# Performance work log

Measured on AMD Instinct MI355X. Metric: run time of the kernel, lower is better.

Reference implementation:

```python
"""One layer of a hybrid bidirectional encoder trunk, applied to two request groups with shared weights.

Inputs:  x_prompt (BATCH, SEQ, D_MODEL), x_sample (DEC_BATCH, DEC_SEQ, D_MODEL), per-layer weights stacked on a leading DEPTH axis.
Outputs: (y_prompt (BATCH, SEQ, D_MODEL), y_sample (DEC_BATCH, DEC_SEQ, D_MODEL)).

Layer: h = RMSNorm_pre(x); one combined projection h @ w_in gives q/k/v/SiLU-gate for mixer A (dilated sliding-window
attention, 3 (window, dilation) head groups, ALiBi, groups combined by softmax denominators), q/k/v/SiLU-gate for mixer B
(2-D neighbourhood attention over a GRID_W-wide token grid with learned 2-D relative bias) and two per-channel merge gates.
Each branch output is multiplied by its SiLU gate, projected to D_MODEL, merged by sigmoid gates, projected once more,
post-RMSNormed and added to the residual.
"""
import math
import jax, jax.numpy as jnp
from jax import lax
import numpy as np

D_MODEL = 1024
BATCH = 16
SEQ = 2048
DEPTH = 1
DEC_BATCH = 32
DEC_SEQ = 2048

HEAD_DIM = 64
DIL_PATTERNS = ((128, 1), (512, 4), (2048, 16))
N_GROUPS_A = 3
HEADS_PER_GROUP_A = 6
N_HEADS_A = N_GROUPS_A * HEADS_PER_GROUP_A
WIDTH_A = N_HEADS_A * HEAD_DIM
DA_QBLOCK = 64
N_HEADS_B = 14
WIDTH_B = N_HEADS_B * HEAD_DIM
GRID_W = 64
NA_KH = 8
NA_KW = 16
NA_QCB = 16
IN_COLS = 4 * WIDTH_A + 4 * WIDTH_B + 2 * D_MODEL
SPLIT_POINTS = (WIDTH_A, 2 * WIDTH_A, 3 * WIDTH_A, 4 * WIDTH_A,
                4 * WIDTH_A + WIDTH_B, 4 * WIDTH_A + 2 * WIDTH_B, 4 * WIDTH_A + 3 * WIDTH_B, 4 * WIDTH_A + 4 * WIDTH_B,
                4 * WIDTH_A + 4 * WIDTH_B + D_MODEL)
RMS_EPS = 1e-6
NEG_INF = -1e30


def rms_norm(x, g):
    xf = x.astype(jnp.float32)
    y = xf * lax.rsqrt(jnp.mean(xf * xf, axis=-1, keepdims=True) + RMS_EPS)
    return (y * g.astype(jnp.float32)).astype(x.dtype)


def alibi_slopes():
    return jnp.asarray((2.0 ** (-8.0 * np.arange(1, N_HEADS_A + 1) / N_HEADS_A)).astype(np.float32))


def dilated_window_attention(q, k, v, window, dilation, slopes):
    """Bidirectional dilated sliding window: query t attends t + j*dilation, |j| <= (window/2)/dilation.
    q, k, v: (b, t, h, e); slopes: (h,). Returns outputs (b, t, h, e) and log-denominators (b, t, h)."""
    b, t, h, e = q.shape
    d = dilation
    L = t // d
    half = (window // 2) // d
    qblk = math.gcd(L, DA_QBLOCK)
    nb = L // qblk
    kl = qblk + 2 * half
    qs = q.reshape(b, nb, qblk, d, h, e)
    pad = ((0, 0), (half, half), (0, 0), (0, 0), (0, 0))
    kp = jnp.pad(k.reshape(b, L, d, h, e), pad)
    vp = jnp.pad(v.reshape(b, L, d, h, e), pad)
    kidx = np.arange(nb)[:, None] * qblk + np.arange(kl)[None, :]
    kb = kp[:, kidx]
    vb = vp[:, kidx]
    s = jnp.einsum('bnqrhe,bnkrhe->bnrhqk', qs, kb, preferred_element_type=jnp.float32) * (e ** -0.5)
    off = np.arange(kl)[None, :] - half - np.arange(qblk)[:, None]
    kpos = kidx - half
    valid = (np.abs(off) <= half)[None] & ((kpos >= 0) & (kpos < L))[:, None, :]
    dist = (np.abs(off) * d).astype(np.float32)
    s = s - slopes[:, None, None] * dist
    s = jnp.where(valid[None, :, None, None], s, NEG_INF)
    lse = jax.nn.logsumexp(s, axis=-1)
    p = jnp.exp(s - lse[..., None])
    o = jnp.einsum('bnrhqk,bnkrhe->bnqrhe', p.astype(v.dtype), vb).reshape(b, t, h, e)
    lse = lse.transpose(0, 1, 4, 2, 3).reshape(b, t, h)
    return o, lse


def neighbourhood_attention(q, k, v, rpb):
    """2-D neighbourhood attention on a (ROWS, GRID_W) grid; window min(NA_KH, ROWS) x NA_KW clamped inside the grid.
    q, k, v: (b, t, h, e); rpb: (h, 2*NA_KH-1, 2*NA_KW-1). Returns (b, t, h, e)."""
    b, t, h, e = q.shape
    rows = t // GRID_W
    kh = min(NA_KH, rows)
    kw = NA_KW
    slab = NA_QCB + kw
    ncb = GRID_W // NA_QCB
    r = np.arange(rows)
    rs = np.clip(r - kh // 2, 0, rows - kh)
    key_rows = rs[:, None] + np.arange(kh)[None, :]
    c0 = np.arange(ncb) * NA_QCB
    s0 = np.clip(c0 - kw // 2, 0, GRID_W - slab)
    key_cols = s0[:, None] + np.arange(slab)[None, :]
    nk = kh * slab
    idx = (key_rows[:, None, :, None] * GRID_W + key_cols[None, :, None, :]).reshape(rows, ncb, nk)
    qcol = c0[:, None] + np.arange(NA_QCB)[None, :]
    cs = np.clip(qcol - kw // 2, 0, GRID_W - kw)
    col_valid = (key_cols[:, None, :] >= cs[:, :, None]) & (key_cols[:, None, :] < cs[:, :, None] + kw)
    valid = np.broadcast_to(col_valid[:, :, None, :], (ncb, NA_QCB, kh, slab)).reshape(ncb, NA_QCB, nk)
    dr = key_rows - r[:, None] + NA_KH - 1
    dc = np.clip(key_cols[:, None, :] - qcol[:, :, None], -(kw - 1), kw - 1) + kw - 1
    bias = rpb[:, dr[:, None, None, :, None], dc[None, :, :, None, :]]
    bias = bias.astype(jnp.float32).reshape(h, rows, ncb, NA_QCB, nk).transpose(1, 2, 0, 3, 4)
    qb = q.reshape(b, rows, ncb, NA_QCB, h, e)
    kb = k[:, idx]
    vb = v[:, idx]
    s = jnp.einsum('brcqhe,brckhe->brchqk', qb, kb, preferred_element_type=jnp.float32) * (e ** -0.5)
    s = s + bias[None]
    s = jnp.where(valid[None, None, :, None, :, :], s, NEG_INF)
    p = jax.nn.softmax(s, axis=-1)
    return jnp.einsum('brchqk,brckhe->brcqhe', p.astype(v.dtype), vb).reshape(b, t, h, e)


def encoder_layer(x, norm_pre, w_in, b_gate, rpb, w_proj_a, w_proj_b, w_out, norm_post):
    b, t, _ = x.shape
    hn = rms_norm(x, norm_pre)
    proj = hn @ w_in
    qa, ka, va, za, qb, kb, vb, zb, ga, gb = jnp.split(proj, SPLIT_POINTS, axis=-1)
    qa = qa.reshape(b, t, N_HEADS_A, HEAD_DIM)
    ka = ka.reshape(b, t, N_HEADS_A, HEAD_DIM)
    va = va.reshape(b, t, N_HEADS_A, HEAD_DIM)
    slopes = alibi_slopes()
    outs, lses = [], []
    for g, (window, dilation) in enumerate(DIL_PATTERNS):
        sl = slice(g * HEADS_PER_GROUP_A, (g + 1) * HEADS_PER_GROUP_A)
        o, lse = dilated_window_attention(qa[:, :, sl], ka[:, :, sl], va[:, :, sl], window, dilation,
                                          slopes[g::N_GROUPS_A])
        outs.append(o)
        lses.append(lse)
    alpha = jax.nn.softmax(jnp.stack(lses, axis=0), axis=0)
    oa = jnp.concatenate([o * alpha[g][..., None].astype(o.dtype) for g, o in enumerate(outs)], axis=2)
    ya = (oa.reshape(b, t, WIDTH_A) * jax.nn.silu(za)) @ w_proj_a
    ob = neighbourhood_attention(qb.reshape(b, t, N_HEADS_B, HEAD_DIM), kb.reshape(b, t, N_HEADS_B, HEAD_DIM),
                                 vb.reshape(b, t, N_HEADS_B, HEAD_DIM), rpb)
    yb = (ob.reshape(b, t, WIDTH_B) * jax.nn.silu(zb)) @ w_proj_b
    merged = jax.nn.sigmoid(ga + b_gate[0]) * ya + jax.nn.sigmoid(gb + b_gate[1]) * yb
    out = merged @ w_out
    return x + rms_norm(out, norm_post)


def setup_inputs(seed: int = 0) -> dict:
    key = jax.random.key(seed)
    ks = jax.random.split(key, 10)
    f32 = jnp.float32
    return {
        "x_prompt": jax.random.normal(ks[0], (BATCH, SEQ, D_MODEL), f32),
        "x_sample": jax.random.normal(ks[1], (DEC_BATCH, DEC_SEQ, D_MODEL), f32),
        "norm_pre": 1.0 + 0.1 * jax.random.normal(ks[2], (DEPTH, D_MODEL), f32),
        "w_in": jax.random.normal(ks[3], (DEPTH, D_MODEL, IN_COLS), f32) * D_MODEL ** -0.5,
        "b_gate": 0.1 * jax.random.normal(ks[4], (DEPTH, 2, D_MODEL), f32),
        "rpb": 0.1 * jax.random.normal(ks[5], (DEPTH, N_HEADS_B, 2 * NA_KH - 1, 2 * NA_KW - 1), f32),
        "w_proj_a": jax.random.normal(ks[6], (DEPTH, WIDTH_A, D_MODEL), f32) * WIDTH_A ** -0.5,
        "w_proj_b": jax.random.normal(ks[7], (DEPTH, WIDTH_B, D_MODEL), f32) * WIDTH_B ** -0.5,
        "w_out": jax.random.normal(ks[8], (DEPTH, D_MODEL, D_MODEL), f32) * D_MODEL ** -0.5,
        "norm_post": 1.0 + 0.1 * jax.random.normal(ks[9], (DEPTH, D_MODEL), f32),
    }


def reference(x_prompt, x_sample, norm_pre, w_in, b_gate, rpb, w_proj_a, w_proj_b, w_out, norm_post):
    y_prompt = x_prompt
    y_sample = x_sample
    for l in range(DEPTH):
        y_prompt = encoder_layer(y_prompt, norm_pre[l], w_in[l], b_gate[l], rpb[l], w_proj_a[l], w_proj_b[l],
                                 w_out[l], norm_post[l])
        y_sample = encoder_layer(y_sample, norm_pre[l], w_in[l], b_gate[l], rpb[l], w_proj_a[l], w_proj_b[l],
                                 w_out[l], norm_post[l])
    return (y_prompt, y_sample)
```

## Files before the change

### kernel.hip

```cpp
#include <hip/hip_runtime.h>
#include <hip/hip_cooperative_groups.h>
#include <cstdio>
#include <cstdint>
namespace cg = cooperative_groups;

constexpr int DM = 1024, SEQ = 2048, NSEQ = 48, MTOT = NSEQ * SEQ;
constexpr int SLAB_SEQ = 16, MS = SLAB_SEQ * SEQ, NSLAB = NSEQ / SLAB_SEQ;
constexpr int WA = 1152, WB = 896, INC = 10240, GW = WA + WB;
constexpr int C_QA = 0, C_KA = 1152, C_VA = 2304, C_ZA = 3456, C_QB = 4608, C_KB = 5504, C_VB = 6400, C_ZB = 7296, C_GA = 8192, C_GB = 9216;
constexpr int NHA = 18, NHB = 14;
constexpr float LOG2E = 1.4426950408889634f;
constexpr float QSCALE = 0.125f * LOG2E;
constexpr float RMS_EPS = 1e-6f;

namespace pg8 {
#define PG8_LAS __attribute__((address_space(3)))
typedef unsigned short bf16_t;
typedef short bf16x8 __attribute__((ext_vector_type(8)));
typedef float f32x4 __attribute__((ext_vector_type(4)));
typedef unsigned u32x4 __attribute__((ext_vector_type(4)));
constexpr int BM = 256, BK = 64, HALF = 128, HTB = HALF * BK * 2, STAGE_BYTES = 8 * HTB, NXCD = 8, WGM = 8;

__host__ __device__ __forceinline__ int lds_byte(int r, int c) { const int st = (r >> 4) * 2 + (c >> 5), rr = r & 15, cc = c & 31, ob = rr * 64 + cc * 2; return st * 1024 + (ob ^ (((ob >> 9) & 1) << 5)); }
__host__ __device__ __forceinline__ void stage_rc(int b, int& R, int& C) { const int st = b / 1024, sb = b % 1024, swz = sb ^ (((sb >> 9) & 1) << 5); R = (st >> 1) * 16 + swz / 64; C = (st & 1) * 32 + (swz % 64) / 2; }
// ... 211 lines not shown
__device__ __forceinline__ float wave_sum(float v) {
#pragma unroll
    for (int o = 1; o < 64; o <<= 1) v += __shfl_xor(v, o);
    return v;
}

__device__ __forceinline__ void p0_transpose_item(const float* W, int K, int N, bf16* WT, int ldt, int koff, bool win, LAS float* scr, int item, int lane) {
    const int nblk = N / 32, kb = item / nblk, nb = item % nblk, k0 = 64 * kb, n0 = 32 * nb;
    const float sc = (win && ((n0 < C_KA) || (n0 >= C_QB && n0 < C_KB))) ? QSCALE : 1.0f;
#pragma unroll 8
    for (int i = 0; i < 32; ++i) { const int kk = 2 * i + (lane >> 5); scr[kk * 33 + (lane & 31)] = W[(size_t)(k0 + kk) * N + n0 + (lane & 31)] * sc; }
    LDS_WAIT(); asm volatile("" ::: "memory");
    const int c = lane & 7;
#pragma unroll
    for (int j = 0; j < 4; ++j) { const int n = (lane >> 3) + 8 * j; const LAS float* s = scr + (8 * c) * 33 + n;
        v4u o; o.x = pk2(s[0 * 33], s[1 * 33]); o.y = pk2(s[2 * 33], s[3 * 33]); o.z = pk2(s[4 * 33], s[5 * 33]); o.w = pk2(s[6 * 33], s[7 * 33]);
        *(v4u*)(WT + (size_t)(n0 + n) * ldt + koff + k0 + 8 * c) = o; }
    LDS_WAIT(); asm volatile("" ::: "memory");
}
__device__ __forceinline__ void rms_row_to_bf16(const float* xrow, const float* g, bf16* orow, int lane) {
    const f32x4* xr = (const f32x4*)xrow + lane; const f32x4* gr = (const f32x4*)g + lane;
    f32x4 v[4]; float s = 0.f;
#pragma unroll
    for (int j = 0; j < 4; ++j) { v[j] = xr[64 * j]; s += (v[j].x * v[j].x + v[j].y * v[j].y) + (v[j].z * v[j].z + v[j].w * v[j].w); }
    const float rstd = 1.f / sqrtf(wave_sum(s) * (1.f / DM) + RMS_EPS);
    unsigned long long* o8 = (unsigned long long*)orow + lane;
#pragma unroll
    for (int j = 0; j < 4; ++j) { const f32x4 gg = gr[64 * j];
        o8[64 * j] = (unsigned long long)pk2(v[j].x * rstd * gg.x, v[j].y * rstd * gg.y) | ((unsigned long long)pk2(v[j].z * rstd * gg.z, v[j].w * rstd * gg.w) << 32); }
}

__device__ __forceinline__ void ld_row64(const bf16* p, float (&f)[64]) {
#pragma unroll
    for (int c = 0; c < 8; ++c) { const v4u w = *(const v4u*)(p + 8 * c);
        f[8 * c + 0] = bflo(w.x); f[8 * c + 1] = bfhi(w.x); f[8 * c + 2] = bflo(w.y); f[8 * c + 3] = bfhi(w.y);
        f[8 * c + 4] = bflo(w.z); f[8 * c + 5] = bfhi(w.z); f[8 * c + 6] = bflo(w.w); f[8 * c + 7] = bfhi(w.w); }
}
__device__ __forceinline__ float dot_row64(const bf16* p, const float (&q)[64]) {
    float s0 = 0.f, s1 = 0.f;
#pragma unroll
    for (int c = 0; c < 8; ++c) { const v4u w = *(const v4u*)(p + 8 * c);
        s0 += q[8 * c + 0] * bflo(w.x); s1 += q[8 * c + 1] * bfhi(w.x); s0 += q[8 * c + 2] * bflo(w.y); s1 += q[8 * c + 3] * bfhi(w.y);
        s0 += q[8 * c + 4] * bflo(w.z); s1 += q[8 * c + 5] * bfhi(w.z); s0 += q[8 * c + 6] * bflo(w.w); s1 += q[8 * c + 7] * bfhi(w.w); }
    return s0 + s1;
}
__device__ __forceinline__ void axpy_row64(const bf16* p, float a, float (&o)[64]) {
#pragma unroll
    for (int c = 0; c < 8; ++c) { const v4u w = *(const v4u*)(p + 8 * c);
        o[8 * c + 0] += a * bflo(w.x); o[8 * c + 1] += a * bfhi(w.x); o[8 * c + 2] += a * bflo(w.y); o[8 * c + 3] += a * bfhi(w.y);
        o[8 * c + 4] += a * bflo(w.z); o[8 * c + 5] += a * bfhi(w.z); o[8 * c + 6] += a * bflo(w.w); o[8 * c + 7] += a * bfhi(w.w); }
}
__device__ __forceinline__ float siluf_(float x) { return x * __builtin_amdgcn_rcpf(1.0f + __builtin_amdgcn_exp2f(-x * LOG2E)); }

__device__ __forceinline__ void naive_attn_a(const bf16* P, bf16* G, float* LSE, long gtid, long nthr) {
    for (long idx = gtid; idx < (long)MS * NHA; idx += nthr) {
        const int hA = (int)(idx / MS), row = (int)(idx % MS), g = hA / 6, j = hA % 6;
        const int d = (g == 0) ? 1 : (g == 1 ? 4 : 16), L = SEQ / d;
        const int sb = row / SEQ, t = row % SEQ, mq = t / d, r = t % d;
        const float slope = exp2f(-8.0f * (float)(g + 3 * j + 1) / 18.0f) * LOG2E * (float)d;
        float q[64], o[64];
        ld_row64(P + (size_t)row * INC + C_QA + hA * 64, q);
#pragma unroll
        for (int e = 0; e < 64; ++e) o[e] = 0.f;
        float m = -1e30f, l = 0.f;
        const int lo = mq - 64 < 0 ? 0 : mq - 64, hi = mq + 64 > L - 1 ? L - 1 : mq + 64;
        for (int mk = lo; mk <= hi; ++mk) {
            const size_t krow = (size_t)(sb * SEQ + mk * d + r);
            const int off = mk > mq ? mk - mq : mq - mk;
            const float s = dot_row64(P + krow * INC + C_KA + hA * 64, q) - slope * (float)off;
            const float mn = fmaxf(m, s), cr = __builtin_amdgcn_exp2f(m - mn), p = __builtin_amdgcn_exp2f(s - mn);
            l = l * cr + p; m = mn;
#pragma unroll
            for (int e = 0; e < 64; ++e) o[e] *= cr;
            axpy_row64(P + krow * INC + C_VA + hA * 64, p, o);
        }
        const float rl = 1.0f / l;
        bf16* op = G + (size_t)row * GW + hA * 64;
#pragma unroll
        for (int c = 0; c < 8; ++c) { v4u w; w.x = pk2(o[8 * c] * rl, o[8 * c + 1] * rl); w.y = pk2(o[8 * c + 2] * rl, o[8 * c + 3] * rl); w.z = pk2(o[8 * c + 4] * rl, o[8 * c + 5] * rl); w.w = pk2(o[8 * c + 6] * rl, o[8 * c + 7] * rl); *(v4u*)(op + 8 * c) = w; }
        LSE[(size_t)row * NHA + hA] = m + log2f(l);
    }
}
__device__ __forceinline__ void naive_attn_b(const bf16* P, bf16* G, const float* rpb, long gtid, long nthr) {
    for (long idx = gtid; idx < (long)MS * NHB; idx += nthr) {
        const int h = (int)(idx / MS), row = (int)(idx % MS);
        const int sb = row / SEQ, t = row % SEQ, r = t / 64, c = t % 64;
        const int rs = r - 4 < 0 ? 0 : (r - 4 > 24 ? 24 : r - 4), cs = c - 8 < 0 ? 0 : (c - 8 > 48 ? 48 : c - 8);
        float q[64], o[64];
        ld_row64(P + (size_t)row * INC + C_QB + h * 64, q);
#pragma unroll
        for (int e = 0; e < 64; ++e) o[e] = 0.f;
        float m = -1e30f, l = 0.f;
        for (int kk = 0; kk < 128; ++kk) {
            const int kr = rs + (kk >> 4), kc = cs + (kk & 15);
            const size_t krow = (size_t)(sb * SEQ + kr * 64 + kc);
            const float bias = rpb[(h * 15 + (kr - r + 7)) * 31 + (kc - c + 15)] * LOG2E;
            const float s = dot_row64(P + krow * INC + C_KB + h * 64, q) + bias;
            const float mn = fmaxf(m, s), cr = __builtin_amdgcn_exp2f(m - mn), p = __builtin_amdgcn_exp2f(s - mn);
            l = l * cr + p; m = mn;
#pragma unroll
            for (int e = 0; e < 64; ++e) o[e] *= cr;
            axpy_row64(P + krow * INC + C_VB + h * 64, p, o);
        }
        const float rl = 1.0f / l;
        float z[64]; ld_row64(P + (size_t)row * INC + C_ZB + h * 64, z);
        bf16* op = G + (size_t)row * GW + WA + h * 64;
#pragma unroll
        for (int cc = 0; cc < 8; ++cc) { v4u w;
            w.x = pk2(o[8 * cc] * rl * siluf_(z[8 * cc]), o[8 * cc + 1] * rl * siluf_(z[8 * cc + 1])); w.y = pk2(o[8 * cc + 2] * rl * siluf_(z[8 * cc + 2]), o[8 * cc + 3] * rl * siluf_(z[8 * cc + 3]));
            w.z = pk2(o[8 * cc + 4] * rl * siluf_(z[8 * cc + 4]), o[8 * cc + 5] * rl * siluf_(z[8 * cc + 5])); w.w = pk2(o[8 * cc + 6] * rl * siluf_(z[8 * cc + 6]), o[8 * cc + 7] * rl * siluf_(z[8 * cc + 7]));
            *(v4u*)(op + 8 * cc) = w; }
    }
}
__device__ __forceinline__ void combine_a(const bf16* P, bf16* G, const float* LSE, long gtid, long nthr) {
    for (long idx = gtid; idx < (long)MS * NHA * 8; idx += nthr) {
        const int c8 = (int)(idx & 7), hA = (int)((idx >> 3) % NHA), row = (int)((idx >> 3) / NHA), j = hA % 6;
        const float l0 = LSE[(size_t)row * NHA + j], l1 = LSE[(size_t)row * NHA + 6 + j], l2 = LSE[(size_t)row * NHA + 12 + j], lm = fmaxf(l0, fmaxf(l1, l2));
        const float e0 = __builtin_amdgcn_exp2f(l0 - lm), e1 = __builtin_amdgcn_exp2f(l1 - lm), e2 = __builtin_amdgcn_exp2f(l2 - lm);
        const float mine = hA < 6 ? e0 : (hA < 12 ? e1 : e2), alpha = mine / (e0 + e1 + e2);
        bf16* gp = G + (size_t)row * GW + hA * 64 + c8 * 8; const v4u o = *(const v4u*)gp, z = *(const v4u*)(P + (size_t)row * INC + C_ZA + hA * 64 + c8 * 8);
        v4u w; w.x = pk2(bflo(o.x) * alpha * siluf_(bflo(z.x)), bfhi(o.x) * alpha * siluf_(bfhi(z.x))); w.y = pk2(bflo(o.y) * alpha * siluf_(bflo(z.y)), bfhi(o.y) * alpha * siluf_(bfhi(z.y)));
        w.z = pk2(bflo(o.z) * alpha * siluf_(bflo(z.z)), bfhi(o.z) * alpha * siluf_(bfhi(z.z))); w.w = pk2(bflo(o.w) * alpha * siluf_(bflo(z.w)), bfhi(o.w) * alpha * siluf_(bfhi(z.w)));
        *(v4u*)gp = w;
    }
}


typedef short bf16x8v __attribute__((ext_vector_type(8)));
typedef float f32x16 __attribute__((ext_vector_type(16)));
typedef short s16x4 __attribute__((ext_vector_type(4)));
constexpr int ATT_VSLOT = 0, ATT_RPB = 65536, ATT_LSE = ATT_RPB + 26112, ATT_ITEM = ATT_LSE + 6144;
constexpr int NA_UNITS = SLAB_SEQ * 6 * 4;
constexpr int NB_ITEMS = SLAB_SEQ * NHB * 8;
__device__ __forceinline__ s16x4 vtr(LAS const char* p) { return __builtin_bit_cast(s16x4, __builtin_amdgcn_ds_read_tr16_b64_v4i16((LAS s16x4*)p)); }
__device__ __forceinline__ unsigned cvtpk(float lo, float hi) { unsigned r; asm volatile("v_cvt_pk_bf16_f32 %0, %1, %2" : "=v"(r) : "v"(lo), "v"(hi)); return r; }
__device__ __forceinline__ int clampi(int v, int lo, int hi) { return v < lo ? lo : (v > hi ? hi : v); }

__device__ __forceinline__ f32x16 qk_tile(const bf16x8v (&kf)[4], const bf16x8v (&qf)[4]) {
    f32x16 sT;
#pragma unroll
    for (int e = 0; e < 16; ++e) sT[e] = 0.f;
#pragma unroll
    for (int s4 = 0; s4 < 4; ++s4) sT = __builtin_amdgcn_mfma_f32_32x32x16_bf16(kf[s4], qf[s4], sT, 0, 0, 0);
    return sT;
}
__device__ __forceinline__ void softmax_pv(f32x16& sT, f32x16 (&oT)[2], float& m, float& l, LAS const char* vtrb) {
    float tm = fmaxf(fmaxf(sT[0], sT[1]), fmaxf(sT[2], sT[3]));
#pragma unroll
    for (int e = 4; e < 16; e += 4) tm = fmaxf(tm, fmaxf(fmaxf(sT[e], sT[e + 1]), fmaxf(sT[e + 2], sT[e + 3])));
    tm = fmaxf(tm, __shfl_xor(tm, 32));
    const float mn = fmaxf(m, tm), cr = __builtin_amdgcn_exp2f(m - mn); m = mn;
    float ps = 0.f;
#pragma unroll
    for (int e = 0; e < 16; ++e) { sT[e] = __builtin_amdgcn_exp2f(sT[e] - mn); ps += sT[e]; }
    l = l * cr + ps;
#pragma unroll
    for (int e = 0; e < 16; ++e) { oT[0][e] *= cr; oT[1][e] *= cr; }
    bf16x8v pf[2];
#pragma unroll
    for (int s2 = 0; s2 < 2; ++s2) { v4u w; w.x = cvtpk(sT[8 * s2 + 0], sT[8 * s2 + 1]); w.y = cvtpk(sT[8 * s2 + 2], sT[8 * s2 + 3]); w.z = cvtpk(sT[8 * s2 + 4], sT[8 * s2 + 5]); w.w = cvtpk(sT[8 * s2 + 6], sT[8 * s2 + 7]); pf[s2] = __builtin_bit_cast(bf16x8v, w); }
#pragma unroll
    for (int dt = 0; dt < 2; ++dt)
#pragma unroll
        for (int s2 = 0; s2 < 2; ++s2) { const s16x4 lo = vtr(vtrb + dt * 2048 + s2 * 1024), hi = vtr(vtrb + dt * 2048 + s2 * 1024 + 512);
            const bf16x8v vf = (bf16x8v){lo[0], lo[1], lo[2], lo[3], hi[0], hi[1], hi[2], hi[3]};
            oT[dt] = __builtin_amdgcn_mfma_f32_32x32x16_bf16(vf, pf[s2], oT[dt], 0, 0, 0); }
}
#define ATT_VWRITE(slot, vc) do { _Pragma("unroll") for (int i_ = 0; i_ < 4; ++i_) { const int idx_ = i_ * 64 + lane, key_ = idx_ >> 3, cc_ = idx_ & 7; \
        *(LAS v4u*)((slot) + (cc_ >> 2) * 2048 + key_ * 64 + (cc_ & 3) * 16) = vc[i_]; } } while (0)

__device__ __forceinline__ void attn_a_wave_unit(const bf16* P, bf16* G, LAS float* lseT, LAS char* vslots, int sb, int j, int c, int wu, int lane) {
    const int g = wu >> 4, u = wu & 15, dsh = 2 * g, d = 1 << dsh, Lq = SEQ >> dsh;
    const int r = u & (d - 1), n = u >> dsh, m0 = (512 >> dsh) * c + 32 * n, hA = g * 6 + j;
    const float slope_d = __builtin_amdgcn_exp2f(-8.0f * (float)(g + 3 * j + 1) / 18.0f) * LOG2E * (float)d;
    const int r32 = lane & 31, hi = lane >> 5;
    const size_t seqrow = (size_t)sb * SEQ;
    const int tq = (m0 + r32) * d + r;
    const bf16* qp = P + (seqrow + tq) * INC + C_QA + hA * 64 + 8 * hi;
    bf16x8v qf[4];
#pragma unroll
    for (int s4 = 0; s4 < 4; ++s4) qf[s4] = *(const bf16x8v*)(qp + 16 * s4);
    const bf16* kbase = P + seqrow * INC + C_KA + hA * 64 + 8 * hi; const bf16* vbase = P + seqrow * INC + C_VA + hA * 64;
    f32x16 oT[2];
#pragma unroll
    for (int e = 0; e < 16; ++e) { oT[0][e] = 0.f; oT[1][e] = 0.f; }
    float m = -1e30f, l = 0.f;
    bf16x8v kfn[4]; v4u vcn[4];
#define A_ISSUE(kt) do { const int mk_ = clampi(m0 - 64 + 32 * (kt) + r32, 0, Lq - 1); const bf16* kp_ = kbase + (size_t)(mk_ * d + r) * INC; \
        _Pragma("unroll") for (int s4 = 0; s4 < 4; ++s4) kfn[s4] = *(const bf16x8v*)(kp_ + 16 * s4); \
        _Pragma("unroll") for (int i_ = 0; i_ < 4; ++i_) { const int idx_ = i_ * 64 + lane, key_ = idx_ >> 3, cc_ = idx_ & 7; const int mv_ = clampi(m0 - 64 + 32 * (kt) + key_, 0, Lq - 1); \
            vcn[i_] = *(const v4u*)(vbase + (size_t)(mv_ * d + r) * INC + cc_ * 8); } } while (0)
    A_ISSUE(0);
    LAS const char* vtr0 = vslots + ((lane >> 4) & 1) * 32 + (lane & 3) * 8 + (4 * hi + ((lane & 15) >> 2)) * 64;
    for (int kt = 0; kt < 5; ++kt) {
        bf16x8v kf[4]; v4u vc[4];
#pragma unroll
        for (int s4 = 0; s4 < 4; ++s4) { kf[s4] = kfn[s4]; vc[s4] = vcn[s4]; }
        if (kt < 4) A_ISSUE(kt + 1);
        LAS char* slot = vslots + (kt & 1) * 4096;
        ATT_VWRITE(slot, vc);
        f32x16 sT = qk_tile(kf, qf);
        const int ob = 32 * kt - 64 - r32 + 4 * hi, mb = m0 - 64 + 32 * kt + 4 * hi;
#pragma unroll
        for (int e = 0; e < 16; ++e) { const int ko = (e & 3) + 8 * (e >> 2), off = ob + ko, mk = mb + ko, ao = off < 0 ? -off : off;
            const bool valid = (ao <= 64) && (mk >= 0) && (mk < Lq);
            sT[e] = valid ? sT[e] - slope_d * (float)ao : -1e30f; }
        softmax_pv(sT, oT, m, l, vtr0 + (kt & 1) * 4096);
    }
#undef A_ISSUE
    const float lt = l + __shfl_xor(l, 32), inv = 1.0f / lt;
    bf16* op = G + (seqrow + tq) * GW + hA * 64 + 4 * hi;
#pragma unroll
    for (int dt = 0; dt < 2; ++dt)
#pragma unroll
        for (int g4 = 0; g4 < 4; ++g4) { unsigned long long w = (unsigned long long)cvtpk(oT[dt][4 * g4] * inv, oT[dt][4 * g4 + 1] * inv) | ((unsigned long long)cvtpk(oT[dt][4 * g4 + 2] * inv, oT[dt][4 * g4 + 3] * inv) << 32);
            *(unsigned long long*)(op + 32 * dt + 8 * g4) = w; }
    if (hi == 0) lseT[(tq - 512 * c) * 3 + g] = m + __builtin_amdgcn_logf(lt);
}
__device__ __forceinline__ void attn_b_wave_unit(const bf16* P, bf16* G, LAS const float* rpbL, LAS char* vslots, int sb, int h, int rp, int cb, int lane) {
    const int r32 = lane & 31, hi = lane >> 5;
    const int r0 = 2 * rp, qr = r0 + (r32 >> 4), qc = 16 * cb + (r32 & 15);
    const int rs_q = clampi(qr - 4, 0, 24), cs_q = clampi(qc - 8, 0, 48);
    const int rsA = clampi(r0 - 4, 0, 24), rsB = clampi(r0 - 3, 0, 24), nk = rsB - rsA + 8, s0 = clampi(16 * cb - 8, 0, 32);
    const size_t seqrow = (size_t)sb * SEQ;
    const int tq = qr * 64 + qc;
    const bf16* qp = P + (seqrow + tq) * INC + C_QB + h * 64 + 8 * hi;
    bf16x8v qf[4];
#pragma unroll
    for (int s4 = 0; s4 < 4; ++s4) qf[s4] = *(const bf16x8v*)(qp + 16 * s4);
    const bf16* kbase = P + (seqrow + s0) * INC + C_KB + h * 64 + 8 * hi; const bf16* vbase = P + (seqrow + s0) * INC + C_VB + h * 64;
    f32x16 oT[2];
#pragma unroll
    for (int e = 0; e < 16; ++e) { oT[0][e] = 0.f; oT[1][e] = 0.f; }
    float m = -1e30f, l = 0.f;
    bf16x8v kfn[4]; v4u vcn[4];
#define B_ISSUE(kt) do { const bf16* kp_ = kbase + (size_t)((rsA + (kt)) * 64 + r32) * INC; \
        _Pragma("unroll") for (int s4 = 0; s4 < 4; ++s4) kfn[s4] = *(const bf16x8v*)(kp_ + 16 * s4); \
        _Pragma("unroll") for (int i_ = 0; i_ < 4; ++i_) { const int idx_ = i_ * 64 + lane, key_ = idx_ >> 3, cc_ = idx_ & 7; \
            vcn[i_] = *(const v4u*)(vbase + (size_t)((rsA + (kt)) * 64 + key_) * INC + cc_ * 8); } } while (0)
    B_ISSUE(0);
    LAS const char* vtr0 = vslots + ((lane >> 4) & 1) * 32 + (lane & 3) * 8 + (4 * hi + ((lane & 15) >> 2)) * 64;
    for (int kt = 0; kt < nk; ++kt) {
        bf16x8v kf[4]; v4u vc[4];
#pragma unroll
        for (int s4 = 0; s4 < 4; ++s4) { kf[s4] = kfn[s4]; vc[s4] = vcn[s4]; }
        if (kt + 1 < nk) B_ISSUE(kt + 1);
        LAS char* slot = vslots + (kt & 1) * 4096;
        ATT_VWRITE(slot, vc);
        f32x16 sT = qk_tile(kf, qf);
        const int kr = rsA + kt; const bool rowv = (kr >= rs_q) && (kr < rs_q + 8);
        LAS const float* brow = rpbL + (h * 15 + (kr - qr + 7)) * 31;
#pragma unroll
        for (int e = 0; e < 16; ++e) { const int kc = s0 + 4 * hi + (e & 3) + 8 * (e >> 2);
            const bool valid = rowv && (kc >= cs_q) && (kc < cs_q + 16);
            const float bias = brow[clampi(kc - qc, -15, 15) + 15];
            sT[e] = valid ? sT[e] + bias : -1e30f; }
        softmax_pv(sT, oT, m, l, vtr0 + (kt & 1) * 4096);
    }
#undef B_ISSUE
    const float lt = l + __shfl_xor(l, 32), inv = 1.0f / lt;
    const bf16* zp = P + (seqrow + tq) * INC + C_ZB + h * 64 + 4 * hi;
    bf16* op = G + (seqrow + tq) * GW + WA + h * 64 + 4 * hi;
#pragma unroll
    for (int dt = 0; dt < 2; ++dt)
#pragma unroll
        for (int g4 = 0; g4 < 4; ++g4) { const unsigned long long z = *(const unsigned long long*)(zp + 32 * dt + 8 * g4); const unsigned zl = (unsigned)z, zh = (unsigned)(z >> 32);
            unsigned long long w = (unsigned long long)cvtpk(oT[dt][4 * g4] * inv * siluf_(bflo(zl)), oT[dt][4 * g4 + 1] * inv * siluf_(bfhi(zl))) |
                                   ((unsigned long long)cvtpk(oT[dt][4 * g4 + 2] * inv * siluf_(bflo(zh)), oT[dt][4 * g4 + 3] * inv * siluf_(bfhi(zh))) << 32);
            *(unsigned long long*)(op + 32 * dt + 8 * g4) = w; }
}
__device__ __forceinline__ void mixer_phase(LAS unsigned char* L, const bf16* P, bf16* G, const float* rpb, unsigned* ctr, int tid) {
    const int lane = tid & 63, wave = __builtin_amdgcn_readfirstlane(tid >> 6);
    LAS float* rpbL = (LAS float*)(L + ATT_RPB); LAS float* lseT = (LAS float*)(L + ATT_LSE); volatile LAS int* itemw = (volatile LAS int*)(L + ATT_ITEM);
    LAS char* vslots = (LAS char*)(L + ATT_VSLOT + wave * 8192);
    for (int i = tid; i < NHB * 15 * 31; i += NTHR) rpbL[i] = rpb[i] * LOG2E;
    for (;;) {
        __syncthreads();
        if (tid == 0) *itemw = (int)atomicAdd(ctr, 1u);
        __syncthreads();
        const int item = __builtin_amdgcn_readfirstlane(*itemw);
        if (item >= NA_UNITS + NB_ITEMS) break;
        if (item < NA_UNITS) {
            const int sb = item / 24, j = (item / 4) % 6, c = item & 3;
            for (int i = 0; i < 6; ++i) attn_a_wave_unit(P, G, lseT, vslots, sb, j, c, wave + 8 * i, lane);
            __syncthreads();
            const size_t row0 = (size_t)sb * SEQ + 512 * c;
            for (int e = tid; e < 512 * 24; e += NTHR) {
                const int tok = e / 24, rem = e - tok * 24, g = rem >> 3, c8 = rem & 7, hA = g * 6 + j;
                const float l0 = lseT[tok * 3], l1 = lseT[tok * 3 + 1], l2 = lseT[tok * 3 + 2], lm = fmaxf(l0, fmaxf(l1, l2));
                const float e0 = __builtin_amdgcn_exp2f(l0 - lm), e1 = __builtin_amdgcn_exp2f(l1 - lm), e2 = __builtin_amdgcn_exp2f(l2 - lm);
                const float alpha = (g == 0 ? e0 : (g == 1 ? e1 : e2)) / (e0 + e1 + e2);
                bf16* gp = G + (row0 + tok) * GW + hA * 64 + c8 * 8; const v4u o = *(const v4u*)gp, z = *(const v4u*)(P + (row0 + tok) * INC + C_ZA + hA * 64 + c8 * 8);
                v4u w; w.x = pk2(bflo(o.x) * alpha * siluf_(bflo(z.x)), bfhi(o.x) * alpha * siluf_(bfhi(z.x))); w.y = pk2(bflo(o.y) * alpha * siluf_(bflo(z.y)), bfhi(o.y) * alpha * siluf_(bfhi(z.y)));
                w.z = pk2(bflo(o.z) * alpha * siluf_(bflo(z.z)), bfhi(o.z) * alpha * siluf_(bfhi(z.z))); w.w = pk2(bflo(o.w) * alpha * siluf_(bflo(z.w)), bfhi(o.w) * alpha * siluf_(bfhi(z.w)));
                *(v4u*)gp = w;
            }
        } else {
            const int it = item - NA_UNITS, sb = it / (NHB * 8), h = (it >> 3) % NHB, pr = it & 7;
            attn_b_wave_unit(P, G, rpbL, vslots, sb, h, 2 * pr + (wave >> 2), wave & 3, lane);
        }
    }
}

struct Args { const float* in[10]; float* out; unsigned char* ws; };
__global__ void __launch_bounds__(NTHR, 2) fwd_megakernel(Args args) {
    extern __shared__ __attribute__((aligned(16))) unsigned char lds[];
    cg::grid_group grid = cg::this_grid();
    LAS unsigned char* L = (LAS unsigned char*)lds;
    const int G = gridDim.x, bx = blockIdx.x;
    const int NGW = G * NWAVES; const long nthr = (long)G * NTHR;
#define PHASE_IDS() int tid = threadIdx.x; asm volatile("" : "+v"(tid)); const int lane = tid & 63, wave = __builtin_amdgcn_readfirstlane(tid >> 6), gw = bx * NWAVES + wave; const long gtid = (long)bx * NTHR + tid; (void)lane; (void)gw; (void)gtid
    unsigned char* ws = args.ws;
    const float *xp = args.in[0], *xs = args.in[1], *norm_pre = args.in[2], *w_in = args.in[3], *b_gate = args.in[4], *rpb = args.in[5], *w_pa = args.in[6], *w_pb = args.in[7], *w_out = args.in[8], *norm_post = args.in[9];
    bf16* WIN = (bf16*)(ws + WS_WIN); bf16* WAB = (bf16*)(ws + WS_WAB); bf16* WOUT = (bf16*)(ws + WS_WOUT);
    float* SS = (float*)(ws + WS_SS); float* LSE = (float*)(ws + WS_LSE); unsigned* CTR = (unsigned*)(ws + WS_CTL);
    bf16* XN = (bf16*)(ws + WS_XN); bf16* PROJ = (bf16*)(ws + WS_PROJ); bf16* GB_ = (bf16*)(ws + WS_G); bf16* MG = (bf16*)(ws + WS_MG);

    {
        PHASE_IDS();
        LAS float* scr = (LAS float*)(L + wave * 16384);
        constexpr int I_IN = (DM / 64) * (INC / 32), I_A = (WA / 64) * (DM / 32), I_B = (WB / 64) * (DM / 32), I_O = (DM / 64) * (DM / 32);
        for (int it = gw; it < I_IN + I_A + I_B + I_O; it += NGW) {
            int r = it;
            if (r < I_IN) { p0_transpose_item(w_in, DM, INC, WIN, DM, 0, true, scr, r, lane); continue; } r -= I_IN;
            if (r < I_A) { p0_transpose_item(w_pa, WA, DM, WAB, GW, 0, false, scr, r, lane); continue; } r -= I_A;
            if (r < I_B) { p0_transpose_item(w_pb, WB, DM, WAB, GW, WA, false, scr, r, lane); continue; } r -= I_B;
            p0_transpose_item(w_out, DM, DM, WOUT, DM, 0, false, scr, r, lane);
        }
        for (long i = gtid; i < MTOT; i += nthr) SS[i] = 0.f;
        if (gtid < 64) CTR[gtid] = 0u;
    }
    for (int s = 0; s < NSLAB; ++s) {
        const float* xsl = (s == 0) ? xp : xs + (size_t)(s - 1) * MS * DM;
        float* osl = args.out + (size_t)s * MS * DM;
        float* sssl = SS + (size_t)s * MS;
        const bf16 *XNp = XN, *WINp = WIN, *WABp = WAB, *WOUTp = WOUT, *MGp = MG; bf16* Gp = GB_;
        asm volatile("" : "+s"(XNp), "+s"(WINp), "+s"(WABp), "+s"(WOUTp), "+s"(MGp), "+s"(Gp));
        { PHASE_IDS(); for (int m = gw; m < MS; m += NGW) rms_row_to_bf16(xsl + (size_t)m * DM, norm_pre, XN + (size_t)m * DM, lane); }
        grid.sync();
        { pg8::Gemm g{XNp, WINp, MS, INC, DM}; pg8::StaticOrder S; S.init(MS, INC, G, bx); pg8::EpiProj E{PROJ, b_gate};
          pg8::gemm_phase<pg8::EpiProj, pg8::StaticOrder>(L, g, S, E); }
        grid.sync();
#ifdef NAIVE_MIXERS
        { PHASE_IDS(); naive_attn_a(PROJ, GB_, LSE, gtid, nthr); }
        { PHASE_IDS(); naive_attn_b(PROJ, GB_, rpb, gtid, nthr); }
        grid.sync();
        { PHASE_IDS(); combine_a(PROJ, GB_, LSE, gtid, nthr); }
#else
        { PHASE_IDS(); mixer_phase(L, PROJ, GB_, rpb, CTR + s, tid); }
#endif
        grid.sync();
        { pg8::Gemm g{Gp, WABp, MS, DM, GW}; pg8::StaticOrder S; S.init(MS, DM, G, bx); pg8::EpiGate E{PROJ, MG};
          pg8::gemm_phase<pg8::EpiGate, pg8::StaticOrder>(L, g, S, E); }
        grid.sync();
        { pg8::Gemm g{MGp, WOUTp, MS, DM, DM}; pg8::StaticOrder S; S.init(MS, DM, G, bx); pg8::EpiOut E{osl, sssl};
          pg8::gemm_phase<pg8::EpiOut, pg8::StaticOrder>(L, g, S, E); }
        grid.sync();
        { PHASE_IDS();
        for (int m = gw; m < MS; m += NGW) {
            const float rstd = 1.f / sqrtf(sssl[m] * (1.f / DM) + RMS_EPS);
            const f32x4* xr = (const f32x4*)(xsl + (size_t)m * DM) + lane; f32x4* tr = (f32x4*)(osl + (size_t)m * DM) + lane; const f32x4* gr = (const f32x4*)norm_post + lane;
#pragma unroll
            for (int j = 0; j < 4; ++j) { const f32x4 t = tr[64 * j], x = xr[64 * j], gg = gr[64 * j]; tr[64 * j] = x + t * rstd * gg; }
        } }
    }
}

extern "C" void kernel_launch(void* const* d_in, const int* in_sizes, int n_in, void* d_out, int out_size, void* d_ws, size_t ws_size, hipStream_t stream) {
    static int grid = 0;
    if (grid == 0) {
        if (n_in != 10 || out_size != MTOT * DM || ws_size < WS_END) { fprintf(stderr, "kernel_launch: bad shapes: n_in %d out %d ws %zu (need %zu)\n", n_in, out_size, ws_size, (size_t)WS_END); grid = -1; return; }
        int dev = 0, cus = 0, per_cu = 0;
        hipGetDevice(&dev); hipDeviceGetAttribute(&cus, hipDeviceAttributeMultiprocessorCount, dev);
        if (hipFuncSetAttribute((const void*)fwd_megakernel, hipFuncAttributeMaxDynamicSharedMemorySize, LDS_BYTES) != hipSuccess) { fprintf(stderr, "kernel_launch: hipFuncSetAttribute failed\n"); grid = -1; return; }
        hipOccupancyMaxActiveBlocksPerMultiprocessor(&per_cu, (const void*)fwd_megakernel, NTHR, LDS_BYTES);
        if (per_cu < 1) { fprintf(stderr, "kernel_launch: occupancy query says %d blocks per CU\n", per_cu); per_cu = 1; }
        (void)hipGetLastError();
        grid = cus;
    }
    if (grid < 0) return;
    Args a{};
    for (int i = 0; i < 10; ++i) a.in[i] = (const float*)d_in[i];
    a.out = (float*)d_out; a.ws = (unsigned char*)d_ws;
    void* kargs[] = {&a};
    hipError_t e = hipLaunchCooperativeKernel((const void*)fwd_megakernel, dim3(grid), dim3(NTHR), kargs, LDS_BYTES, stream);
    if (e != hipSuccess) fprintf(stderr, "cooperative launch failed: %s (grid %d)\n", hipGetErrorString(e), grid);
}
```

Before: 4.666 ms.

## Replace cooperative grid syncs with hierarchical per-XCD atomic barrier

```diff
diff --git a/kernel.hip b/kernel.hip
--- a/kernel.hip
+++ b/kernel.hip
@@ -537,11 +537,78 @@
     }
 }
 
+
+#define XB_TMO      128
+#define XB_XCNT(j)  (256  + 64 * (j))
+#define XB_XSUB(j)  (1280 + 64 * (j))
+#define XB_XGEN(j)  (2304 + 64 * (j))
+#define XB_TOP      3328
+#define XB_TOPGEN   3392
+#define XCD_BAR_WORDS 3456
+#define XB_SPIN_CAP (1u << 18)
+__device__ __forceinline__ unsigned xb_ld(unsigned* p)              { return __hip_atomic_load(p, __ATOMIC_RELAXED, __HIP_MEMORY_SCOPE_AGENT); }
+__device__ __forceinline__ unsigned xb_add(unsigned* p, unsigned v) { return __hip_atomic_fetch_add(p, v, __ATOMIC_RELAXED, __HIP_MEMORY_SCOPE_AGENT); }
+__device__ __forceinline__ unsigned xb_xcc_id() { return (unsigned)__builtin_amdgcn_s_getreg((3 << 11) | 20) & 0xFu; }
+#define XB_SPIN(cond, bar) do { unsigned _sp = 0; while (cond) { __builtin_amdgcn_s_sleep(1); \
+    if ((++_sp & 255u) == 0u) { if (xb_ld(&(bar)[XB_TMO])) break; if (_sp > XB_SPIN_CAP) { atomicAdd(&(bar)[XB_TMO], 1u); break; } } } } while (0)
+struct XcdBarrier { unsigned* bar; unsigned x; volatile LAS unsigned* st; };
+__device__ __forceinline__ XcdBarrier xcd_barrier_post(unsigned* bar, volatile LAS unsigned* st) {
+    XcdBarrier b; b.bar = bar; b.x = xb_xcc_id(); b.st = st;
+    if (threadIdx.x == 0) (void)xb_add(&bar[XB_XCNT(b.x)], 1u);
+    return b;
+}
+__device__ __forceinline__ void xcd_barrier_complete(unsigned* bar, unsigned x, unsigned& nloc, unsigned& nx) {
+    const unsigned G = gridDim.x * gridDim.y * gridDim.z;
+    unsigned sum, cnt, mine, sp = 0u;
+    for (;;) {
+        sum = 0u; cnt = 0u; mine = 0u;
+#pragma unroll
+        for (unsigned j = 0; j < 16; ++j) { const unsigned c = xb_ld(&bar[XB_XCNT(j)]); sum += c; cnt += (c > 0u) ? 1u : 0u; mine = (j == x) ? c : mine; }
+        if (sum == G) break;
+        __builtin_amdgcn_s_sleep(1);
+        if ((++sp & 255u) == 0u) { if (xb_ld(&bar[XB_TMO])) break; if (sp > XB_SPIN_CAP) { atomicAdd(&bar[XB_TMO], 1u); break; } }
+    }
+    nloc = mine > 0u ? mine : 1u; nx = cnt > 0u ? cnt : 1u;
+}
+__device__ __forceinline__ void xcd_barrier(const XcdBarrier& b) {
+    asm volatile("s_waitcnt vmcnt(0)" ::: "memory");
+    __syncthreads();
+    if (threadIdx.x == 0) {
+        unsigned* bar = b.bar;
+        __builtin_amdgcn_s_waitcnt(0);
+        unsigned nloc = b.st[0], nx = b.st[1];
+        if (nloc == 0u) { xcd_barrier_complete(bar, b.x, nloc, nx); b.st[0] = nloc; b.st[1] = nx; }
+        const unsigned old = xb_add(&bar[XB_XSUB(b.x)], 1u);
+        const unsigned gen = old / nloc;
+        if (old + 1u == (gen + 1u) * nloc) {
+            __builtin_amdgcn_fence(__ATOMIC_RELEASE, "agent");
+            asm volatile("s_waitcnt vmcnt(0)" ::: "memory");
+            const unsigned og = xb_add(&bar[XB_TOP], 1u);
+            const unsigned tg = og / nx;
+            if (og + 1u == (tg + 1u) * nx) xb_add(&bar[XB_TOPGEN], 1u);
+            else XB_SPIN(xb_ld(&bar[XB_TOPGEN]) == tg, bar);
+            __builtin_amdgcn_fence(__ATOMIC_ACQUIRE, "agent");
+            xb_add(&bar[XB_XGEN(b.x)], 1u);
+            asm volatile("s_waitcnt vmcnt(0)" ::: "memory");
+        } else {
+            XB_SPIN(xb_ld(&bar[XB_XGEN(b.x)]) == gen, bar);
+            __builtin_amdgcn_fence(__ATOMIC_ACQUIRE, "agent");
+            asm volatile("s_waitcnt vmcnt(0)" ::: "memory");
+        }
+    }
+    __syncthreads();
+}
+
 struct Args { const float* in[10]; float* out; unsigned char* ws; };
 __global__ void __launch_bounds__(NTHR, 2) fwd_megakernel(Args args) {
     extern __shared__ __attribute__((aligned(16))) unsigned char lds[];
     cg::grid_group grid = cg::this_grid();
     LAS unsigned char* L = (LAS unsigned char*)lds;
+    volatile LAS unsigned* MISC = (volatile LAS unsigned*)(L + LDS_BYTES - 64);
+    if (threadIdx.x < 16) MISC[threadIdx.x] = 0u;
+    __syncthreads();
+    XcdBarrier xbar = xcd_barrier_post((unsigned*)(args.ws + WS_CTL) + 4096, MISC + 8);
+#define GRID_BAR() xcd_barrier(xbar)
     const int G = gridDim.x, bx = blockIdx.x;
     const int NGW = G * NWAVES; const long nthr = (long)G * NTHR;
 #define PHASE_IDS() int tid = threadIdx.x; asm volatile("" : "+v"(tid)); const int lane = tid & 63, wave = __builtin_amdgcn_readfirstlane(tid >> 6), gw = bx * NWAVES + wave; const long gtid = (long)bx * NTHR + tid; (void)lane; (void)gw; (void)gtid
@@ -572,25 +639,25 @@
         const bf16 *XNp = XN, *WINp = WIN, *WABp = WAB, *WOUTp = WOUT, *MGp = MG; bf16* Gp = GB_;
         asm volatile("" : "+s"(XNp), "+s"(WINp), "+s"(WABp), "+s"(WOUTp), "+s"(MGp), "+s"(Gp));
         { PHASE_IDS(); for (int m = gw; m < MS; m += NGW) rms_row_to_bf16(xsl + (size_t)m * DM, norm_pre, XN + (size_t)m * DM, lane); }
-        grid.sync();
+        if (s == 0) grid.sync(); else GRID_BAR();
         { pg8::Gemm g{XNp, WINp, MS, INC, DM}; pg8::StaticOrder S; S.init(MS, INC, G, bx); pg8::EpiProj E{PROJ, b_gate};
           pg8::gemm_phase<pg8::EpiProj, pg8::StaticOrder>(L, g, S, E); }
-        grid.sync();
+        GRID_BAR();
 #ifdef NAIVE_MIXERS
         { PHASE_IDS(); naive_attn_a(PROJ, GB_, LSE, gtid, nthr); }
         { PHASE_IDS(); naive_attn_b(PROJ, GB_, rpb, gtid, nthr); }
-        grid.sync();
+        GRID_BAR();
         { PHASE_IDS(); combine_a(PROJ, GB_, LSE, gtid, nthr); }
 #else
         { PHASE_IDS(); mixer_phase(L, PROJ, GB_, rpb, CTR + s, tid); }
 #endif
-        grid.sync();
+        GRID_BAR();
         { pg8::Gemm g{Gp, WABp, MS, DM, GW}; pg8::StaticOrder S; S.init(MS, DM, G, bx); pg8::EpiGate E{PROJ, MG};
           pg8::gemm_phase<pg8::EpiGate, pg8::StaticOrder>(L, g, S, E); }
-        grid.sync();
+        GRID_BAR();
         { pg8::Gemm g{MGp, WOUTp, MS, DM, DM}; pg8::StaticOrder S; S.init(MS, DM, G, bx); pg8::EpiOut E{osl, sssl};
           pg8::gemm_phase<pg8::EpiOut, pg8::StaticOrder>(L, g, S, E); }
-        grid.sync();
+        GRID_BAR();
         { PHASE_IDS();
         for (int m = gw; m < MS; m += NGW) {
             const float rstd = 1.f / sqrtf(sssl[m] * (1.f / DM) + RMS_EPS);
@@ -614,6 +681,7 @@
         grid = cus;
     }
     if (grid < 0) return;
+    if (hipMemsetAsync((char*)d_ws + WS_CTL, 0, 65536, stream) != hipSuccess) { fprintf(stderr, "kernel_launch: memset failed\n"); return; }
     Args a{};
     for (int i = 0; i < 10; ++i) a.in[i] = (const float*)d_in[i];
     a.out = (float*)d_out; a.ws = (unsigned char*)d_ws;
```

Measured after the change: 4.353 ms. -6.7%, faster.
